# Kernel tuning notes

Hardware: AMD Instinct MI355X
Metric: run time of the kernel (lower is better)

Reference implementation:

```python
import jax, jax.numpy as jnp
from jax import lax
import numpy as np

D_MODEL = 1024
BATCH = 8
SEQ = 2048
DEPTH = 2

SB_HEADS = 8
SB_HEAD_DIM = 64
SB_WIDTH = SB_HEADS * SB_HEAD_DIM
SB_BLOCK = 128
SSD_WIDTH = D_MODEL
SSD_HEAD_DIM = 64
SSD_HEADS = SSD_WIDTH // SSD_HEAD_DIM
SSD_GROUPS = 2
SSD_STATE = 64
SSD_CONV = 4
SSD_CHUNK = 128
SSD_CONV_CH = SSD_WIDTH + 2 * SSD_GROUPS * SSD_STATE
RW_HEAD_DIM = 64
RW_WIDTH = D_MODEL // 2
RW_HEADS = RW_WIDTH // RW_HEAD_DIM
RW_DECAY_RANK = 64
RW_ICLR_RANK = 64
N_BRANCH = 3
SB_COLS = 4 * SB_WIDTH
SSD_COLS = SSD_WIDTH + SSD_CONV_CH + SSD_HEADS
RW_COLS = 4 * RW_WIDTH + RW_DECAY_RANK + RW_ICLR_RANK
GATE_COLS = N_BRANCH * D_MODEL
N_IN = SB_COLS + SSD_COLS + RW_COLS + GATE_COLS
RMS_EPS = 1e-6
GN_EPS = 64e-5


def _split(x, sizes):
    idx = np.cumsum(sizes)[:-1].tolist()
    return jnp.split(x, idx, axis=-1)


def rms_norm(x, g):
    xf = x.astype(jnp.float32)
    y = xf * lax.rsqrt(jnp.mean(xf * xf, axis=-1, keepdims=True) + RMS_EPS)
    return (y * g.astype(jnp.float32)).astype(x.dtype)


def stick_breaking_attention(q, k, v):
    b, s, h, dh = q.shape
    scale = dh ** -0.5
    outs = []
    for i in range(s // SB_BLOCK):
        q0 = i * SB_BLOCK
        end = q0 + SB_BLOCK
        qb, kb, vb = q[:, q0:end], k[:, :end], v[:, :end]
        z = jnp.einsum('bqhd,bkhd->bhqk', qb, kb).astype(jnp.float32) * scale
        t_idx = q0 + jnp.arange(SB_BLOCK)
        s_idx = jnp.arange(end)
        mask = s_idx[None, :] < t_idx[:, None]
        log_beta = jax.nn.log_sigmoid(z)
        log_keep = jnp.where(mask, jax.nn.log_sigmoid(-z), 0.0)
        after = lax.cumsum(log_keep, axis=3, reverse=True) - log_keep
        att = jnp.where(mask, jnp.exp(log_beta + after), 0.0)
        outs.append(jnp.einsum('bhqk,bkhd->bqhd', att.astype(v.dtype), vb))
    return jnp.concatenate(outs, axis=1).reshape(b, s, h * dh)


def causal_depthwise_conv(x, w, bias):
    kw, ch = w.shape
    y = lax.conv_general_dilated(x, w[:, None, :], window_strides=(1,), padding=[(kw - 1, 0)],
                                 dimension_numbers=('NWC', 'WIO', 'NWC'), feature_group_count=ch)
    return y + bias


def segsum(a):
    t = a.shape[-1]
    rep = jnp.broadcast_to(a[..., None], a.shape + (t,))
    strict = jnp.tril(jnp.ones((t, t), dtype=bool), -1)
    cs = jnp.cumsum(jnp.where(strict, rep, 0), axis=-2)
    return jnp.where(jnp.tril(jnp.ones((t, t), dtype=bool)), cs, -jnp.inf)


def ssd_mixer(xbc_raw, dt_raw, conv_w, conv_b, dt_bias, a_log, d_skip):
    b, s, _ = xbc_raw.shape
    c, l, g = s // SSD_CHUNK, SSD_CHUNK, SSD_GROUPS
    j, p, n = SSD_HEADS // SSD_GROUPS, SSD_HEAD_DIM, SSD_STATE
    xbc = jax.nn.silu(causal_depthwise_conv(xbc_raw, conv_w, conv_b))
    xs, bm, cm = _split(xbc, [SSD_WIDTH, g * n, g * n])
    xs = xs.reshape(b, c, l, g, j, p)
    bm = bm.reshape(b, c, l, g, n)
    cm = cm.reshape(b, c, l, g, n)
    dt = jax.nn.softplus(dt_raw + dt_bias).reshape(b, c, l, g, j)
    a_head = -jnp.exp(a_log).reshape(g, j)
    da = jnp.moveaxis(dt * a_head, 2, -1)
    x_dt = xs * dt[..., None]
    a_cs = jnp.cumsum(da, axis=-1)
    decay_in = jnp.exp(segsum(da))
    cb = jnp.einsum('bclgn,bcsgn->bcgls', cm, bm)
    y_diag = jnp.einsum('bcgls,bcgjls,bcsgjp->bclgjp', cb, decay_in, x_dt)
    decay_states = jnp.exp(a_cs[..., -1:] - a_cs)
    states = jnp.einsum('bclgn,bcgjl,bclgjp->bcgjpn', bm, decay_states, x_dt)
    last = jnp.pad(jnp.moveaxis(a_cs[..., -1], 1, -1), [(0, 0), (0, 0), (0, 0), (1, 0)])
    decay_chunk = jnp.exp(segsum(last))
    states_p = jnp.concatenate([jnp.zeros_like(states[:, :1]), states], axis=1)
    new_states = jnp.einsum('bgjzc,bcgjpn->bzgjpn', decay_chunk, states_p)
    prev_states = new_states[:, :-1]
    y_off = jnp.einsum('bclgn,bcgjpn,bcgjl->bclgjp', cm, prev_states, jnp.exp(a_cs))
    y = y_diag + y_off + xs * d_skip.reshape(g, j)[:, :, None]
    return y.reshape(b, s, SSD_WIDTH)


def _rwkv7_step(state, inp):
    r_t, w_t, k_t, v_t, kk_t, a_t = inp
    sa = jnp.einsum('bhij,bhj->bhi', state, -kk_t)
    state = (state * w_t[:, :, None, :] + sa[..., None] * (kk_t * a_t)[:, :, None, :]
             + v_t[..., None] * k_t[:, :, None, :])
    y_t = jnp.einsum('bhij,bhj->bhi', state, r_t)
    return state, y_t


def rwkv7_mixer(slab, mu, w0, w_up, a0, a_up, k_k, k_a, r_k, ln_g, ln_b):
    b, s, _ = slab.shape
    hh, nn = RW_HEADS, RW_HEAD_DIM
    prev = jnp.pad(slab[:, :-1], [(0, 0), (1, 0), (0, 0)])
    mixed = slab + (prev - slab) * mu
    r, k, v, gate, w_lo, a_lo = _split(mixed, [RW_WIDTH] * 4 + [RW_DECAY_RANK, RW_ICLR_RANK])
    w = -jax.nn.softplus(-(w0 + jnp.tanh(w_lo) @ w_up)) - 0.5
    decay = jnp.exp(-jnp.exp(w.astype(jnp.float32)))
    a = jax.nn.sigmoid(a0 + a_lo @ a_up)
    kk = (k * k_k).reshape(b, s, hh, nn).astype(jnp.float32)
    kk = kk / jnp.maximum(jnp.sqrt(jnp.sum(kk * kk, axis=-1, keepdims=True)), 1e-12)
    k = k * (1 + (a - 1) * k_a)
    heads = lambda t: t.reshape(b, s, hh, nn).astype(jnp.float32)
    r4, k4, v4, a4, w4 = heads(r), heads(k), heads(v), heads(a), heads(decay)
    seq_first = lambda t: jnp.moveaxis(t, 1, 0)
    state0 = jnp.zeros((b, hh, nn, nn), jnp.float32)
    _, ys = lax.scan(_rwkv7_step, state0,
                     (seq_first(r4), seq_first(w4), seq_first(k4), seq_first(v4), seq_first(kk), seq_first(a4)))
    y = jnp.moveaxis(ys, 0, 1)
    mean = jnp.mean(y, axis=-1, keepdims=True)
    var = jnp.mean(jnp.square(y - mean), axis=-1, keepdims=True)
    y = ((y - mean) * lax.rsqrt(var + GN_EPS)).reshape(b, s, RW_WIDTH) * ln_g + ln_b
    bonus = jnp.sum(r4 * k4 * r_k, axis=-1, keepdims=True) * v4
    y = y + bonus.reshape(b, s, RW_WIDTH)
    return y.astype(slab.dtype), gate


def hybrid_layer(x, norm_g, w_in, conv_w, conv_b, dt_bias, a_log, d_skip, ssd_norm_g,
                 rw_mu, rw_w0, rw_w_up, rw_a0, rw_a_up, rw_k_k, rw_k_a, rw_r_k, rw_ln_g, rw_ln_b,
                 w_out_sb, w_out_ssd, w_out_rw, w_o):
    b, s, _ = x.shape
    h = rms_norm(x, norm_g)
    proj = h @ w_in
    sb_cols, ssd_cols, rw_cols, gate_cols = _split(proj, [SB_COLS, SSD_COLS, RW_COLS, GATE_COLS])
    q, k, v, sb_gate = _split(sb_cols, [SB_WIDTH] * 4)
    shp = (b, s, SB_HEADS, SB_HEAD_DIM)
    y_sb = stick_breaking_attention(q.reshape(shp), k.reshape(shp), v.reshape(shp)) * jax.nn.silu(sb_gate)
    z, xbc, dt_raw = _split(ssd_cols, [SSD_WIDTH, SSD_CONV_CH, SSD_HEADS])
    y_ssd = ssd_mixer(xbc, dt_raw, conv_w, conv_b, dt_bias, a_log, d_skip)
    y_ssd = rms_norm(y_ssd * jax.nn.silu(z), ssd_norm_g)
    y_rw, rw_gate = rwkv7_mixer(rw_cols, rw_mu, rw_w0, rw_w_up, rw_a0, rw_a_up, rw_k_k, rw_k_a,
                                rw_r_k, rw_ln_g, rw_ln_b)
    y_rw = y_rw * jax.nn.silu(rw_gate)
    g_sb, g_ssd, g_rw = _split(jax.nn.sigmoid(gate_cols), [D_MODEL] * N_BRANCH)
    merged = g_sb * (y_sb @ w_out_sb) + g_ssd * (y_ssd @ w_out_ssd) + g_rw * (y_rw @ w_out_rw)
    return x + merged @ w_o


def setup_inputs(seed: int = 0) -> dict:
    key = jax.random.key(seed)
    ks = jax.random.split(key, 24)
    f32 = jnp.float32
    nrm = lambda k, shp, sc: jax.random.normal(k, shp, f32) * sc
    dt0 = jnp.exp(jax.random.uniform(ks[5], (DEPTH, SSD_HEADS), f32, np.log(1e-3), np.log(1e-1)))
    return {
        "x": nrm(ks[0], (BATCH, SEQ, D_MODEL), 1.0),
        "norm_g": 1.0 + nrm(ks[1], (DEPTH, D_MODEL), 0.02),
        "w_in": nrm(ks[2], (DEPTH, D_MODEL, N_IN), D_MODEL ** -0.5),
        "conv_w": nrm(ks[3], (DEPTH, SSD_CONV, SSD_CONV_CH), SSD_CONV ** -0.5),
        "conv_b": nrm(ks[4], (DEPTH, SSD_CONV_CH), 0.02),
        "dt_bias": dt0 + jnp.log(-jnp.expm1(-dt0)),
        "a_log": jnp.log(jax.random.uniform(ks[6], (DEPTH, SSD_HEADS), f32, 1.0, 16.0)),
        "d_skip": 1.0 + nrm(ks[7], (DEPTH, SSD_HEADS), 0.02),
        "ssd_norm_g": 1.0 + nrm(ks[8], (DEPTH, SSD_WIDTH), 0.02),
        "rw_mu": jax.random.uniform(ks[9], (DEPTH, RW_COLS), f32, 0.0, 1.0),
        "rw_w0": jax.random.uniform(ks[10], (DEPTH, RW_WIDTH), f32, -6.0, -1.0),
        "rw_w_up": nrm(ks[11], (DEPTH, RW_DECAY_RANK, RW_WIDTH), 0.1),
        "rw_a0": nrm(ks[12], (DEPTH, RW_WIDTH), 0.1),
        "rw_a_up": nrm(ks[13], (DEPTH, RW_ICLR_RANK, RW_WIDTH), 0.1),
        "rw_k_k": 0.85 + nrm(ks[14], (DEPTH, RW_WIDTH), 0.02),
        "rw_k_a": 1.0 + nrm(ks[15], (DEPTH, RW_WIDTH), 0.02),
        "rw_r_k": nrm(ks[16], (DEPTH, RW_HEADS, RW_HEAD_DIM), 0.1),
        "rw_ln_g": 1.0 + nrm(ks[17], (DEPTH, RW_WIDTH), 0.02),
        "rw_ln_b": nrm(ks[18], (DEPTH, RW_WIDTH), 0.02),
        "w_out_sb": nrm(ks[19], (DEPTH, SB_WIDTH, D_MODEL), SB_WIDTH ** -0.5),
        "w_out_ssd": nrm(ks[20], (DEPTH, SSD_WIDTH, D_MODEL), SSD_WIDTH ** -0.5),
        "w_out_rw": nrm(ks[21], (DEPTH, RW_WIDTH, D_MODEL), RW_WIDTH ** -0.5),
        "w_o": nrm(ks[22], (DEPTH, D_MODEL, D_MODEL), D_MODEL ** -0.5),
        "final_g": 1.0 + nrm(ks[23], (D_MODEL,), 0.02),
    }


def reference(x, norm_g, w_in, conv_w, conv_b, dt_bias, a_log, d_skip, ssd_norm_g,
              rw_mu, rw_w0, rw_w_up, rw_a0, rw_a_up, rw_k_k, rw_k_a, rw_r_k, rw_ln_g, rw_ln_b,
              w_out_sb, w_out_ssd, w_out_rw, w_o, final_g):
    for i in range(DEPTH):
        x = hybrid_layer(x, norm_g[i], w_in[i], conv_w[i], conv_b[i], dt_bias[i], a_log[i], d_skip[i],
                         ssd_norm_g[i], rw_mu[i], rw_w0[i], rw_w_up[i], rw_a0[i], rw_a_up[i], rw_k_k[i],
                         rw_k_a[i], rw_r_k[i], rw_ln_g[i], rw_ln_b[i], w_out_sb[i], w_out_ssd[i],
                         w_out_rw[i], w_o[i])
    return rms_norm(x, final_g)
```

## Files before the change

kernel.hip:

```cpp
#include <hip/hip_runtime.h>
#include <hip/hip_cooperative_groups.h>
#include <cstdio>
namespace cg = cooperative_groups;

#define LAS __attribute__((address_space(3)))
typedef unsigned short bf16_t;
typedef short bf16x8 __attribute__((ext_vector_type(8)));
typedef float f32x4 __attribute__((ext_vector_type(4)));
typedef unsigned u32x4 __attribute__((ext_vector_type(4)));
typedef unsigned u32x2 __attribute__((ext_vector_type(2)));

constexpr int TOK = 16384, SEQ = 2048, DM = 1024, NIN = 9616;
constexpr int LDP = 7680;
constexpr int C_Q = 0, C_K = 512, C_V = 1024, C_SBG = 1536, C_Z = 2048, C_XBC = 3072, C_RW = 4352, C_DT = 6528, C_H = 6656;
constexpr int C_M = 0, C_G = 3072, C_YRW = 4352;
constexpr int R_GATE = 6656, R_SB = 9728, R_SSD = 10752, R_RWO = 11776, R_WO = 12800, WT_ROWS = 13824;
constexpr size_t OFF_P = 0, SZ_P = (size_t)TOK * LDP * 2;
constexpr size_t OFF_WT = OFF_P + SZ_P, SZ_WT = (size_t)WT_ROWS * 1024 * 2;
constexpr size_t OFF_YRAW = OFF_WT + SZ_WT, SZ_YRAW = (size_t)TOK * 512 * 2;
constexpr size_t OFF_SSQ = OFF_YRAW + SZ_YRAW, SZ_SSQ = (size_t)TOK * 32 * 4;
constexpr size_t OFF_RSTD = OFF_SSQ + SZ_SSQ, SZ_RSTD = (size_t)TOK * 4;
constexpr size_t OFF_BONUS = OFF_RSTD + SZ_RSTD, SZ_BONUS = (size_t)TOK * 8 * 4;
constexpr size_t OFF_BAR = OFF_BONUS + SZ_BONUS, SZ_BAR = 16384;
constexpr size_t OFF_BCC = OFF_BAR + SZ_BAR, SZ_BCC = (size_t)TOK * 256 * 2;
// ... 330 lines not shown
                f32x4 s4 = (f32x4){0.f, 0.f, 0.f, 0.f};
                s4 = __builtin_amdgcn_mfma_f32_16x16x32_bf16(k0, qf0, s4, 0, 0, 0);
                s4 = __builtin_amdgcn_mfma_f32_16x16x32_bf16(k1, qf1, s4, 0, 0, 0);
#pragma unroll
                for (int r = 0; r < 4; ++r) { const float z = s4[r] * 0.125f; const bool mk = (kt * 64 + 16 * sub + 4 * g + r) < t;
                    const float l = fminf(z, 0.f) - 0.69314718f * __builtin_amdgcn_logf(1.f + __expf(-fabsf(z)));
                    lb[sub][r] = mk ? l : -1e30f; lk[sub][r] = mk ? (l - z) : 0.f; }
            }
            bf16x8 hi[2];
#pragma unroll
            for (int ks = 0; ks < 2; ++ks) {
                unsigned hw[4];
#pragma unroll
                for (int w2 = 0; w2 < 4; ++w2) { const int sub = 2 * ks + (w2 >> 1), r0 = (w2 & 1) * 2; const float a0 = lk[sub][r0], a1 = lk[sub][r0 + 1];
                    hw[w2] = cvt_pk_bf16(a0, a1); }
                u32x4 hv = (u32x4){hw[0], hw[1], hw[2], hw[3]};
                hi[ks] = __builtin_bit_cast(bf16x8, hv);
            }
            f32x4 aft[4];
#pragma unroll
            for (int a = 0; a < 4; ++a) { f32x4 c = (f32x4){0.f, 0.f, 0.f, 0.f};
#pragma unroll
                for (int ks = 0; ks < 2; ++ks) c = __builtin_amdgcn_mfma_f32_16x16x32_bf16(TT[a][ks], hi[ks], c, 0, 0, 0);
                aft[a] = c; }
            float tot = aft[0][0] + lk[0][0];
            tot = __shfl(tot, lq);
            bf16x8 pf[2];
#pragma unroll
            for (int ks = 0; ks < 2; ++ks) { unsigned pw[4];
#pragma unroll
                for (int w2 = 0; w2 < 4; ++w2) { const int sub = 2 * ks + (w2 >> 1), r0 = (w2 & 1) * 2;
                    const float e0 = __expf(lb[sub][r0] + aft[sub][r0] + R), e1 = __expf(lb[sub][r0 + 1] + aft[sub][r0 + 1] + R);
                    pw[w2] = cvt_pk_bf16(e0, e1); }
                u32x4 pv = (u32x4){pw[0], pw[1], pw[2], pw[3]}; pf[ks] = __builtin_bit_cast(bf16x8, pv); }
            R += tot;
#pragma unroll
            for (int ds = 0; ds < 4; ++ds)
#pragma unroll
                for (int ks = 0; ks < 2; ++ks) { const bf16_t* vp = Vt + (16 * ds + lq) * 68 + 32 * ks + 4 * g;
                    const u32x2 v0 = *(const u32x2*)vp, v1 = *(const u32x2*)(vp + 16);
                    u32x4 vv = (u32x4){v0.x, v0.y, v1.x, v1.y};
                    o[ds] = __builtin_amdgcn_mfma_f32_16x16x32_bf16(__builtin_bit_cast(bf16x8, vv), pf[ks], o[ds], 0, 0, 0); }
        }
        if (__any(R > -104.f) && lane == 0) flg[f1] = 1;
        if (kt > 0) stage_write(shm + (cur ^ 1) * ABUF, kvn, vvn);
        cur ^= 1; ++itn;
    }
#pragma unroll
    for (int ds = 0; ds < 4; ++ds) { bf16_t* gp = P + (rowbase + t) * LDP + C_SBG + h * 64 + 16 * ds + 4 * g;
        const u32x2 gv = *(const u32x2*)gp;
        u32x2 ov; ov.x = cvt_pk_bf16(o[ds][0] * siluf_(bf_lo(gv.x)), o[ds][1] * siluf_(bf_hi(gv.x))); ov.y = cvt_pk_bf16(o[ds][2] * siluf_(bf_lo(gv.y)), o[ds][3] * siluf_(bf_hi(gv.y)));
        *(u32x2*)gp = ov; }
    __syncthreads();
}

__device__ __forceinline__ void bc_prepass(const Params& p, int layer, int blk, int nblk) {
    const bf16_t* P = (const bf16_t*)(p.ws + OFF_P); bf16_t* BCc = (bf16_t*)(p.ws + OFF_BCC);
    const float* cw = p.in[3] + (size_t)layer * 4 * 1280; const float* cb = p.in[4] + layer * 1280;
    const int gt = blk * 512 + opaque_tid(), gs = nblk * 512;
    const int c = (gt & 63) * 4, chn = 1024 + c;
    const f32x4 bias = *(const f32x4*)(cb + chn);
    f32x4 w[4];
#pragma unroll
    for (int k = 0; k < 4; ++k) w[k] = *(const f32x4*)(cw + k * 1280 + chn);
    for (int idx0 = gt; idx0 < TOK * 64; idx0 += 4 * gs) {
        u32x2 xv[4][4]; bool ok[4];
#pragma unroll
        for (int u = 0; u < 4; ++u) { const int idx = idx0 + u * gs; ok[u] = idx < TOK * 64; const int tok = ok[u] ? (idx >> 6) : 0; const int t = tok & (SEQ - 1);
            const bf16_t* xp = P + (size_t)tok * LDP + C_XBC + chn;
#pragma unroll
            for (int k = 0; k < 4; ++k) { const int ts = t - 3 + k; const unsigned xm = ts >= 0 ? 0xFFFFFFFFu : 0u;
                u32x2 x = *(const u32x2*)(xp + (ptrdiff_t)(ts >= 0 ? k - 3 : 0) * LDP); x.x &= xm; x.y &= xm; xv[u][k] = x; } }
#pragma unroll
        for (int u = 0; u < 4; ++u) { const int idx = idx0 + u * gs; const int tok = ok[u] ? (idx >> 6) : 0;
            f32x4 a = bias;
#pragma unroll
            for (int k = 0; k < 4; ++k) { a[0] += w[k][0] * bf_lo(xv[u][k].x); a[1] += w[k][1] * bf_hi(xv[u][k].x); a[2] += w[k][2] * bf_lo(xv[u][k].y); a[3] += w[k][3] * bf_hi(xv[u][k].y); }
            u32x2 o; o.x = cvt_pk_bf16(siluf_(a[0]), siluf_(a[1])); o.y = cvt_pk_bf16(siluf_(a[2]), siluf_(a[3]));
            if (ok[u]) *(u32x2*)(BCc + (size_t)tok * 256 + c) = o; }
    }
}

__device__ __forceinline__ void ssd_item(const Params& p, int layer, unsigned char* shm, int item) {
    const int ph = item & 1, hh = (item >> 1) & 15, b = item >> 5, grp = hh >> 3;
    bf16_t* P = (bf16_t*)(p.ws + OFF_P); float* SSQ = (float*)(p.ws + OFF_SSQ);
    const int tid = opaque_tid(), wave = tid >> 6, lane = tid & 63, lq = lane & 15, g = lane >> 4;
    const size_t rowbase = (size_t)b * SEQ;
    const float* cw = p.in[3] + (size_t)layer * 4 * 1280; const float* cb = p.in[4] + layer * 1280;
    const float dtb = p.in[5][layer * 16 + hh], Aneg = -__expf(p.in[6][layer * 16 + hh]), Dsk = p.in[7][layer * 16 + hh];
    float* XS = (float*)shm;
    float* YS = XS + 2048;
    float* DTs = YS + 2048;
    float* ACS = DTs + 64;
    bf16_t* Cb = (bf16_t*)(ACS + 64);
    bf16_t* Bb = Cb + 64 * 72;
    bf16_t* BT = Bb + 64 * 72;
    bf16_t* Mx = BT + 64 * 72;
    bf16_t* XT = Mx + 64 * 72;
    bf16_t* XwT = XT + 32 * 72;
    bf16_t* SbT = XwT + 32 * 72;
    f32x4 Sacc = (f32x4){0.f, 0.f, 0.f, 0.f};
    const bf16_t* BCc = (const bf16_t*)(p.ws + OFF_BCC);
    const int x_tt = tid >> 3, x_c = (tid & 7) * 4, x_chn = hh * 64 + ph * 32 + x_c;
    const int bc_q = tid & 7;
    const f32x4 xbias = *(const f32x4*)(cb + x_chn);
    f32x4 xw[4];
#pragma unroll
    for (int k = 0; k < 4; ++k) xw[k] = *(const f32x4*)(cw + k * 1280 + x_chn);
    u32x2 sx[4]; u32x4 bc0, bc1; bf16_t sdt = 0;
    auto ssd_load = [&](int tb) {
        const int t = tb + x_tt;
        const bf16_t* xp = P + (rowbase + t) * LDP + C_XBC + x_chn;
#pragma unroll
        for (int k = 0; k < 4; ++k) { const int ts = t - 3 + k; const unsigned xm = ts >= 0 ? 0xFFFFFFFFu : 0u;
            u32x2 xv = *(const u32x2*)(xp + (ptrdiff_t)(ts >= 0 ? k - 3 : 0) * LDP); xv.x &= xm; xv.y &= xm; sx[k] = xv; }
        const bf16_t* bp = BCc + (rowbase + t) * 256 + (bc_q < 4 ? grp * 64 + bc_q * 16 : 128 + grp * 64 + (bc_q - 4) * 16);
        bc0 = *(const u32x4*)bp; bc1 = *(const u32x4*)(bp + 8);
        if (tid < 64) sdt = P[(rowbase + tb + tid) * LDP + C_DT + hh];
    };
    ssd_load(0);
    for (int ch = 0; ch < SEQ / 64; ++ch) {
        const int t0 = ch * 64;
        __syncthreads();
        const int o_tt = tid >> 3, o_p4 = (tid & 7) * 4;
        bf16_t* zp = P + (rowbase + t0 + o_tt) * LDP + C_Z + hh * 64 + ph * 32 + o_p4;
        const u32x2 zv = *(const u32x2*)zp;
        { f32x4 a = xbias;
#pragma unroll
            for (int k = 0; k < 4; ++k) { a[0] += xw[k][0] * bf_lo(sx[k].x); a[1] += xw[k][1] * bf_hi(sx[k].x); a[2] += xw[k][2] * bf_lo(sx[k].y); a[3] += xw[k][3] * bf_hi(sx[k].y); }
            a[0] = siluf_(a[0]); a[1] = siluf_(a[1]); a[2] = siluf_(a[2]); a[3] = siluf_(a[3]);
            const unsigned q0 = cvt_pk_bf16(a[0], a[1]), q1 = cvt_pk_bf16(a[2], a[3]); const int tt = x_tt, c = x_c;
            *(f32x4*)(XS + tt * 32 + c) = a;
            XT[(c + 0) * 72 + tt] = (bf16_t)(q0 & 0xFFFF); XT[(c + 1) * 72 + tt] = (bf16_t)(q0 >> 16); XT[(c + 2) * 72 + tt] = (bf16_t)(q1 & 0xFFFF); XT[(c + 3) * 72 + tt] = (bf16_t)(q1 >> 16);
            if (bc_q < 4) { const int n = bc_q * 16; *(u32x4*)(Bb + tt * 72 + n) = bc0; *(u32x4*)(Bb + tt * 72 + n + 8) = bc1;
                const unsigned wv[8] = {bc0.x, bc0.y, bc0.z, bc0.w, bc1.x, bc1.y, bc1.z, bc1.w};
#pragma unroll
                for (int e = 0; e < 8; ++e) { BT[(n + 2 * e) * 72 + tt] = (bf16_t)(wv[e] & 0xFFFF); BT[(n + 2 * e + 1) * 72 + tt] = (bf16_t)(wv[e] >> 16); } }
            else { const int n = (bc_q - 4) * 16; *(u32x4*)(Cb + tt * 72 + n) = bc0; *(u32x4*)(Cb + tt * 72 + n + 8) = bc1; } }
        if (tid < 64) { const float dt = softplusf_(bf2f(sdt) + dtb); DTs[tid] = dt;
            float x = dt * Aneg;
#pragma unroll
            for (int o = 1; o < 64; o <<= 1) { const float v = __shfl_up(x, o); if (lane >= o) x += v; }
            ACS[tid] = x; }
        if (ch + 1 < SEQ / 64) ssd_load(t0 + 64);
        __syncthreads();
        const float acsL = ACS[63];
        { const int pp = tid >> 4, s4 = (tid & 15) * 4; float v[4];
#pragma unroll
            for (int e = 0; e < 4; ++e) { const int sidx = s4 + e; v[e] = XS[sidx * 32 + pp] * DTs[sidx] * __expf(acsL - ACS[sidx]); }
            *(u32x2*)(XwT + pp * 72 + s4) = (u32x2){cvt_pk_bf16(v[0], v[1]), cvt_pk_bf16(v[2], v[3])}; }
        { const int pi = wave >> 2, ni = wave & 3;
#pragma unroll
            for (int r = 0; r < 4; ++r) SbT[(16 * pi + 4 * g + r) * 72 + 16 * ni + lq] = (bf16_t)(cvt_pk_bf16(Sacc[r], 0.f) & 0xFFFF); }
        { const int ti = wave >> 1;
#pragma unroll
            for (int sj = 0; sj < 2; ++sj) { const int si = 2 * (wave & 1) + sj;
                f32x4 acc = (f32x4){0.f, 0.f, 0.f, 0.f};
                if (si <= ti) {
                    const bf16_t* ap = Cb + (16 * ti + lq) * 72 + 8 * g; const bf16_t* bp = Bb + (16 * si + lq) * 72 + 8 * g;
                    acc = __builtin_amdgcn_mfma_f32_16x16x32_bf16(*(const bf16x8*)ap, *(const bf16x8*)bp, acc, 0, 0, 0);
                    acc = __builtin_amdgcn_mfma_f32_16x16x32_bf16(*(const bf16x8*)(ap + 32), *(const bf16x8*)(bp + 32), acc, 0, 0, 0);
                }
                const int sidx = 16 * si + lq; const float as = ACS[sidx], ds = DTs[sidx];
#pragma unroll
                for (int r = 0; r < 4; ++r) { const int t = 16 * ti + 4 * g + r; const float val = (sidx <= t) ? acc[r] * __expf(ACS[t] - as) * ds : 0.f;
                    Mx[t * 72 + sidx] = (bf16_t)(cvt_pk_bf16(val, 0.f) & 0xFFFF); } } }
        __syncthreads();
        { const int ti = wave >> 1, pi = wave & 1;
            const bf16_t* ap = Mx + (16 * ti + lq) * 72 + 8 * g; const bf16_t* bp = XT + (16 * pi + lq) * 72 + 8 * g;
            const bf16_t* cp = Cb + (16 * ti + lq) * 72 + 8 * g; const bf16_t* sp = SbT + (16 * pi + lq) * 72 + 8 * g;
            f32x4 a1 = (f32x4){0.f, 0.f, 0.f, 0.f}, a2 = (f32x4){0.f, 0.f, 0.f, 0.f};
            a1 = __builtin_amdgcn_mfma_f32_16x16x32_bf16(*(const bf16x8*)ap, *(const bf16x8*)bp, a1, 0, 0, 0);
            a1 = __builtin_amdgcn_mfma_f32_16x16x32_bf16(*(const bf16x8*)(ap + 32), *(const bf16x8*)(bp + 32), a1, 0, 0, 0);
            a2 = __builtin_amdgcn_mfma_f32_16x16x32_bf16(*(const bf16x8*)cp, *(const bf16x8*)sp, a2, 0, 0, 0);
            a2 = __builtin_amdgcn_mfma_f32_16x16x32_bf16(*(const bf16x8*)(cp + 32), *(const bf16x8*)(sp + 32), a2, 0, 0, 0);
#pragma unroll
            for (int r = 0; r < 4; ++r) { const int t = 16 * ti + 4 * g + r, pc = 16 * pi + lq;
                YS[t * 32 + pc] = a1[r] + __expf(ACS[t]) * a2[r] + Dsk * XS[t * 32 + pc]; } }
        { const int pi = wave >> 2, ni = wave & 3; const float dl = __expf(acsL);
            Sacc = Sacc * dl;
            const bf16_t* ap = XwT + (16 * pi + lq) * 72 + 8 * g; const bf16_t* bp = BT + (16 * ni + lq) * 72 + 8 * g;
            Sacc = __builtin_amdgcn_mfma_f32_16x16x32_bf16(*(const bf16x8*)ap, *(const bf16x8*)bp, Sacc, 0, 0, 0);
            Sacc = __builtin_amdgcn_mfma_f32_16x16x32_bf16(*(const bf16x8*)(ap + 32), *(const bf16x8*)(bp + 32), Sacc, 0, 0, 0); }
        __syncthreads();
        { const int tt = o_tt, p4 = o_p4; const f32x4 y4 = *(const f32x4*)(YS + tt * 32 + p4);
            const float u0 = y4[0] * siluf_(bf_lo(zv.x)), u1 = y4[1] * siluf_(bf_hi(zv.x)), u2 = y4[2] * siluf_(bf_lo(zv.y)), u3 = y4[3] * siluf_(bf_hi(zv.y));
            u32x2 ov; ov.x = cvt_pk_bf16(u0, u1); ov.y = cvt_pk_bf16(u2, u3); *(u32x2*)zp = ov;
            float q = u0 * u0 + u1 * u1 + u2 * u2 + u3 * u3;
            q += __shfl_xor(q, 1); q += __shfl_xor(q, 2); q += __shfl_xor(q, 4);
            if ((tid & 7) == 0) SSQ[(rowbase + t0 + tt) * 32 + hh * 2 + ph] = q; }
    }
    __syncthreads();
}

__device__ __forceinline__ float fast_tanh(float x) { return 1.f - 2.f * __builtin_amdgcn_rcpf(1.f + __expf(2.f * x)); }
__device__ __forceinline__ void pbar4(LAS volatile unsigned* cnt, unsigned& tgt, int lane) {
    tgt += 4u;
    asm volatile("s_waitcnt lgkmcnt(0)" ::: "memory");
    if (lane == 0) __hip_atomic_fetch_add((LAS unsigned*)cnt, 1u, __ATOMIC_RELAXED, __HIP_MEMORY_SCOPE_WORKGROUP);
    while (*cnt < tgt) __builtin_amdgcn_s_sleep(1);
    asm volatile("" ::: "memory");
}
__device__ __forceinline__ void rwkv_item(const Params& p, int layer, unsigned char* shm, int item) {
    const int half = item & 1, h = (item >> 1) & 7, b = item >> 4;
    bf16_t* P = (bf16_t*)(p.ws + OFF_P); bf16_t* YRAW = (bf16_t*)(p.ws + OFF_YRAW); float* BONUS = (float*)(p.ws + OFF_BONUS);
    const int tid = opaque_tid(), wave = tid >> 6, lane = tid & 63, lq = lane & 15, g = lane >> 4;
    const size_t rowbase = (size_t)b * SEQ;
    const float* mu = p.in[9] + layer * 2176;
    const float* w0 = p.in[10] + layer * 512; const float* wup = p.in[11] + (size_t)layer * 64 * 512;
    const float* a0 = p.in[12] + layer * 512; const float* aup = p.in[13] + (size_t)layer * 64 * 512;
    const float* kkp = p.in[14] + layer * 512; const float* kap = p.in[15] + layer * 512; const float* rkp = p.in[16] + layer * 512;
    constexpr int SETF = 6 * 2048;
    float* SET0 = (float*)shm;
    float* AA = SET0 + 2 * SETF;
    float* Yb = AA + 2048;
    bf16_t* WLb = (bf16_t*)(Yb + 2048);
    bf16_t* ALb = WLb + 32 * 72;
    LAS volatile unsigned* pcnt = (LAS volatile unsigned*)((LAS unsigned char*)shm + (2 * SETF + 2048 + 2048) * 4 + 2 * 32 * 72 * 2);
    const int csub = wave & 3;
    bf16x8 bfr[2][2]; float lw0[2];
#pragma unroll
    for (int mat = 0; mat < 2; ++mat) { const float* up = (mat ? aup : wup) + h * 64 + csub * 16 + lq;
#pragma unroll
        for (int ks = 0; ks < 2; ++ks) { unsigned w[4];
#pragma unroll
            for (int e2 = 0; e2 < 4; ++e2) { const int m0 = 32 * ks + 8 * g + 2 * e2; w[e2] = cvt_pk_bf16(up[(size_t)m0 * 512], up[(size_t)(m0 + 1) * 512]); }
            u32x4 wv = (u32x4){w[0], w[1], w[2], w[3]}; bfr[mat][ks] = __builtin_bit_cast(bf16x8, wv); }
        lw0[mat] = (mat ? a0 : w0)[h * 64 + csub * 16 + lq]; }
    const int ej = (tid & 15) * 4;
    const f32x4 c_kk = *(const f32x4*)(kkp + h * 64 + ej), c_ka = *(const f32x4*)(kap + h * 64 + ej), c_rk = *(const f32x4*)(rkp + h * 64 + ej);
    const f32x4 mu_r = *(const f32x4*)(mu + h * 64 + ej), mu_k = *(const f32x4*)(mu + 512 + h * 64 + ej), mu_v = *(const f32x4*)(mu + 1024 + h * 64 + ej);
    const f32x4 mu_w = *(const f32x4*)(mu + 2048 + ej), mu_a = *(const f32x4*)(mu + 2112 + ej);
    f32x4 sA = (f32x4){0.f, 0.f, 0.f, 0.f}, sB = (f32x4){0.f, 0.f, 0.f, 0.f};
    const int irow = half * 32 + (wave & 3) * 8 + g * 2;
    unsigned ptgt = 0u;
    const int pm = tid - 256, e2t = pm >> 4;
    u32x2 cva[2][5], pva[2][5];
    auto rw_load = [&](int ch) {
#pragma unroll
        for (int ps = 0; ps < 2; ++ps) { const int tl = e2t + 16 * ps, t = ch * 32 + tl; const bf16_t* cur = P + (rowbase + t) * LDP + C_RW; const bool hp = t > 0; const bf16_t* prv = hp ? cur - LDP : cur;
#pragma unroll
            for (int i = 0; i < 5; ++i) { const int col = (i == 0 ? h * 64 : i == 1 ? 512 + h * 64 : i == 2 ? 1024 + h * 64 : i == 3 ? 2048 : 2112) + ej;
                cva[ps][i] = *(const u32x2*)(cur + col); pva[ps][i] = *(const u32x2*)(prv + col); } }
    };
    auto prep = [&](int ch, float* SET) {
        float* Rm = SET; float* Km = SET + 2048; float* Vm = SET + 4096; float* DEC = SET + 6144; float* KK = SET + 8192; float* BB = SET + 10240;
#pragma unroll
        for (int ps = 0; ps < 2; ++ps) { const int tl = e2t + 16 * ps, t = ch * 32 + tl; const unsigned pmask = t > 0 ? 0xFFFFFFFFu : 0u;
#pragma unroll
            for (int i = 0; i < 5; ++i) {
                const u32x2 cv = cva[ps][i]; u32x2 pv = pva[ps][i]; pv.x &= pmask; pv.y &= pmask;
                const f32x4 m4 = i == 0 ? mu_r : i == 1 ? mu_k : i == 2 ? mu_v : i == 3 ? mu_w : mu_a;
                float c[4] = {bf_lo(cv.x), bf_hi(cv.x), bf_lo(cv.y), bf_hi(cv.y)}; const float q[4] = {bf_lo(pv.x), bf_hi(pv.x), bf_lo(pv.y), bf_hi(pv.y)};
#pragma unroll
                for (int e = 0; e < 4; ++e) c[e] = c[e] + (q[e] - c[e]) * m4[e];
                if (i == 0) *(f32x4*)(Rm + tl * 64 + ej) = (f32x4){c[0], c[1], c[2], c[3]};
                else if (i == 1) *(f32x4*)(Km + tl * 64 + ej) = (f32x4){c[0], c[1], c[2], c[3]};
                else if (i == 2) *(f32x4*)(Vm + tl * 64 + ej) = (f32x4){c[0], c[1], c[2], c[3]};
                else if (i == 3) { u32x2 o; o.x = cvt_pk_bf16(fast_tanh(c[0]), fast_tanh(c[1])); o.y = cvt_pk_bf16(fast_tanh(c[2]), fast_tanh(c[3])); *(u32x2*)(WLb + tl * 72 + ej) = o; }
                else { u32x2 o; o.x = cvt_pk_bf16(c[0], c[1]); o.y = cvt_pk_bf16(c[2], c[3]); *(u32x2*)(ALb + tl * 72 + ej) = o; } } }
        if (ch + 1 < SEQ / 32) rw_load(ch + 1);
        pbar4(pcnt, ptgt, lane);
#pragma unroll
        for (int mat = 0; mat < 2; ++mat)
#pragma unroll
            for (int ts = 0; ts < 2; ++ts) { const bf16_t* ap = (mat ? ALb : WLb) + (16 * ts + lq) * 72 + 8 * g;
                const bf16x8 a0f = *(const bf16x8*)ap, a1f = *(const bf16x8*)(ap + 32);
                f32x4 c = (f32x4){0.f, 0.f, 0.f, 0.f};
                c = __builtin_amdgcn_mfma_f32_16x16x32_bf16(a0f, bfr[mat][0], c, 0, 0, 0);
                c = __builtin_amdgcn_mfma_f32_16x16x32_bf16(a1f, bfr[mat][1], c, 0, 0, 0);
#pragma unroll
                for (int r = 0; r < 4; ++r) { const int tt = 16 * ts + 4 * g + r; const float x = lw0[mat] + c[r];
                    if (mat == 0) DEC[tt * 64 + csub * 16 + lq] = __expf(-0.60653066f * sigmoidf_(x));
// ... 122 lines not shown
__device__ __forceinline__ unsigned xb_ld(unsigned* p)              { return __hip_atomic_load(p, __ATOMIC_RELAXED, __HIP_MEMORY_SCOPE_AGENT); }
__device__ __forceinline__ unsigned xb_add(unsigned* p, unsigned v) { return __hip_atomic_fetch_add(p, v, __ATOMIC_RELAXED, __HIP_MEMORY_SCOPE_AGENT); }
__device__ __forceinline__ unsigned xb_xcc_id() { return (unsigned)__builtin_amdgcn_s_getreg((3 << 11) | 20) & 0xFu; }
#define XB_SPIN(cond, bar) do { unsigned _sp = 0; while (cond) { __builtin_amdgcn_s_sleep(1); \
    if ((++_sp & 255u) == 0u) { if (xb_ld(&(bar)[XB_TMO])) break; if (_sp > XB_SPIN_CAP) { atomicAdd(&(bar)[XB_TMO], 1u); break; } } } } while (0)
struct XcdBarrier { unsigned* bar; unsigned x; volatile LAS unsigned* st; };
__device__ __forceinline__ XcdBarrier xcd_barrier_post(unsigned* bar, volatile LAS unsigned* st) {
    XcdBarrier b; b.bar = bar; b.x = xb_xcc_id(); b.st = st;
    if (threadIdx.x == 0) (void)xb_add(&bar[XB_XCNT(b.x)], 1u);
    return b;
}
__device__ __forceinline__ void xcd_barrier_complete(unsigned* bar, unsigned x, unsigned& nloc, unsigned& nx) {
    const unsigned G = gridDim.x * gridDim.y * gridDim.z;
    unsigned sum, cnt, mine, sp = 0u;
    for (;;) {
        sum = 0u; cnt = 0u; mine = 0u;
#pragma unroll
        for (unsigned j = 0; j < 16; ++j) { const unsigned c = xb_ld(&bar[XB_XCNT(j)]); sum += c; cnt += (c > 0u) ? 1u : 0u; mine = (j == x) ? c : mine; }
        if (sum == G) break;
        __builtin_amdgcn_s_sleep(1);
        if ((++sp & 255u) == 0u) { if (xb_ld(&bar[XB_TMO])) break; if (sp > XB_SPIN_CAP) { atomicAdd(&bar[XB_TMO], 1u); break; } }
    }
    nloc = mine > 0u ? mine : 1u; nx = cnt > 0u ? cnt : 1u;
}
__device__ __forceinline__ void xcd_barrier(const XcdBarrier& b) {
    asm volatile("s_waitcnt vmcnt(0)" ::: "memory");
    __syncthreads();
    if (threadIdx.x == 0) {
        unsigned* bar = b.bar;
        __builtin_amdgcn_s_waitcnt(0);
        unsigned nloc = b.st[0], nx = b.st[1];
        if (nloc == 0u) { xcd_barrier_complete(bar, b.x, nloc, nx); b.st[0] = nloc; b.st[1] = nx; }
        const unsigned old = xb_add(&bar[XB_XSUB(b.x)], 1u);
        const unsigned gen = old / nloc;
        if (old + 1u == (gen + 1u) * nloc) {
            __builtin_amdgcn_fence(__ATOMIC_RELEASE, "agent");
            asm volatile("s_waitcnt vmcnt(0)" ::: "memory");
            const unsigned og = xb_add(&bar[XB_TOP], 1u);
            const unsigned tg = og / nx;
            if (og + 1u == (tg + 1u) * nx) xb_add(&bar[XB_TOPGEN], 1u);
            else XB_SPIN(xb_ld(&bar[XB_TOPGEN]) == tg, bar);
            __builtin_amdgcn_fence(__ATOMIC_ACQUIRE, "agent");
            xb_add(&bar[XB_XGEN(b.x)], 1u);
            asm volatile("s_waitcnt vmcnt(0)" ::: "memory");
        } else {
            XB_SPIN(xb_ld(&bar[XB_XGEN(b.x)]) == gen, bar);
            __builtin_amdgcn_fence(__ATOMIC_ACQUIRE, "agent");
            asm volatile("s_waitcnt vmcnt(0)" ::: "memory");
        }
    }
    __syncthreads();
}

#define GSYNC() xcd_barrier(xb)
__global__ void __launch_bounds__(512, 2) mega(Params p) {
    extern __shared__ __attribute__((aligned(16))) unsigned char shm[];
    cg::grid_group grid = cg::this_grid();
    volatile LAS unsigned* xst = (volatile LAS unsigned*)((LAS unsigned char*)shm + LDS_BYTES - 16);
    if (threadIdx.x == 0) { xst[0] = 0u; xst[1] = 0u; }
    __syncthreads();
    const XcdBarrier xb = xcd_barrier_post((unsigned*)(p.ws + OFF_BAR), xst);
    const char* Pc = (const char*)(p.ws + OFF_P); const char* WTc = (const char*)(p.ws + OFF_WT);
    bf16_t* P = (bf16_t*)(p.ws + OFF_P);
    const int G = gridDim.x, c = blockIdx.x;
    for (int layer = 0; layer < 2; ++layer) {
        phase0(p, layer, shm);
        if (layer == 0) grid.sync(); else GSYNC();
        { SchedInproj S{Pc, WTc, G, c}; EpiInproj E{P}; pg8::gemm_phase<true>((LAS unsigned char*)shm, S, E); }
        GSYNC();
        { const int Gh = G >> 1;
            constexpr int ATT_B = 896;
            if (c < Gh) { for (int it = c; it < 128; it += Gh) rwkv_item(p, layer, shm, it);
                for (int it = ATT_B + c; it < 1024; it += Gh) attn_item(p, shm, it); }
            else { const int c2 = c - Gh;
                bc_prepass(p, layer, c2, G - Gh);
                asm volatile("s_waitcnt vmcnt(0)" ::: "memory");
                __syncthreads();
                if (threadIdx.x == 0) { unsigned* cw_ = (unsigned*)(p.ws + OFF_BAR) + 3520; const unsigned need = (unsigned)(G - Gh) * (unsigned)(layer + 1);
                    __builtin_amdgcn_fence(__ATOMIC_RELEASE, "agent"); asm volatile("s_waitcnt vmcnt(0)" ::: "memory");
                    (void)xb_add(cw_, 1u);
                    unsigned sp_ = 0; while (xb_ld(cw_) < need) { __builtin_amdgcn_s_sleep(2); if (++sp_ > (1u << 22)) break; }
                    __builtin_amdgcn_fence(__ATOMIC_ACQUIRE, "agent"); asm volatile("s_waitcnt vmcnt(0)" ::: "memory"); }
                __syncthreads();
                for (int it = c2; it < 256; it += Gh) ssd_item(p, layer, shm, it);
                for (int it = c2; it < ATT_B; it += Gh) attn_item(p, shm, it); } }
        GSYNC();
        rw_post(p, layer);
        GSYNC();
        { SchedC1 S{Pc, WTc, G, c}; EpiC1 E{P, (const float*)(p.ws + OFF_RSTD)}; pg8::gemm_phase<true>((LAS unsigned char*)shm, S, E); }
        GSYNC();
        { SchedOut S{Pc, WTc, G, c}; EpiOut E{layer == 0 ? p.in[0] : p.out, p.out}; pg8::gemm_phase<false>((LAS unsigned char*)shm, S, E); }
        GSYNC();
    }
    { const int tid = opaque_tid(), wave = tid >> 6, lane = tid & 63; const float* fg = p.in[23];
        for (int row = blockIdx.x * 8 + wave; row < TOK; row += gridDim.x * 8) { float* xr = p.out + (size_t)row * DM;
            f32x4 v[4]; float ss = 0.f;
#pragma unroll
            for (int i = 0; i < 4; ++i) { v[i] = *(const f32x4*)(xr + i * 256 + lane * 4); ss += v[i][0] * v[i][0] + v[i][1] * v[i][1] + v[i][2] * v[i][2] + v[i][3] * v[i][3]; }
            ss = wave_sum(ss);
            const float rs = rsqrtf(ss * (1.f / DM) + 1e-6f);
#pragma unroll
            for (int i = 0; i < 4; ++i) { const f32x4 g = *(const f32x4*)(fg + i * 256 + lane * 4); *(f32x4*)(xr + i * 256 + lane * 4) = v[i] * rs * g; } } }
}

extern "C" void kernel_launch(void* const* d_in, const int* in_sizes, int n_in, void* d_out, int out_size, void* d_ws, size_t ws_size, hipStream_t stream) {
    static int grid_blocks = 0;
    if (grid_blocks == 0) {
        if (n_in != 24 || out_size != TOK * DM || ws_size < WS_NEED) { fprintf(stderr, "kernel_launch: unexpected shapes (n_in %d out %d ws %zu need %zu)\n", n_in, out_size, ws_size, (size_t)WS_NEED); grid_blocks = -1; return; }
        int dev = 0, cus = 0, per_cu = 0;
        hipGetDevice(&dev);
        hipDeviceGetAttribute(&cus, hipDeviceAttributeMultiprocessorCount, dev);
        hipFuncSetAttribute((const void*)mega, hipFuncAttributeMaxDynamicSharedMemorySize, LDS_BYTES);
        hipOccupancyMaxActiveBlocksPerMultiprocessor(&per_cu, (const void*)mega, 512, LDS_BYTES);
        if (per_cu < 1) { fprintf(stderr, "kernel_launch: occupancy query says %d blocks per CU\n", per_cu); grid_blocks = -1; return; }
        if (per_cu > 1) per_cu = 1;
        grid_blocks = cus * per_cu;
        grid_blocks &= ~7;
    }
    if (grid_blocks < 0) return;
    Params p{};
    for (int i = 0; i < 24; ++i) p.in[i] = (const float*)d_in[i];
    p.out = (float*)d_out; p.ws = (unsigned char*)d_ws;
    (void)hipMemsetAsync((unsigned char*)d_ws + OFF_BAR, 0, SZ_BAR, stream);
    void* args[] = {&p};
    hipError_t e = hipLaunchCooperativeKernel((const void*)mega, dim3(grid_blocks), dim3(512), args, LDS_BYTES, stream);
    if (e != hipSuccess) fprintf(stderr, "cooperative launch failed: %s (grid %d)\n", hipGetErrorString(e), grid_blocks);
}
```

Baseline: 1.909 ms.

## Process full 64-wide SSD head per work item instead of two half-heads

Each SSD work item now covers all 64 head channels of one (batch, head) pair instead of splitting the head into two 32-channel halves. The C·B mask matrix, decay cumsum, B/C loads and transposes are built once per chunk and reused across both channel halves, where before they were computed twice. The cost is twice the per-item work, more shared memory and registers, and half as many items (128) to spread over the cooperative grid, which may hurt load balance. The SSQ second slot is written as zero so downstream sums stay correct.

Result: faster. 1.824 ms (-4.5%).

```diff
diff --git a/kernel.hip b/kernel.hip
--- a/kernel.hip
+++ b/kernel.hip
@@ -436,38 +436,40 @@
 }
 
 __device__ __forceinline__ void ssd_item(const Params& p, int layer, unsigned char* shm, int item) {
-    const int ph = item & 1, hh = (item >> 1) & 15, b = item >> 5, grp = hh >> 3;
+    const int hh = item & 15, b = item >> 4, grp = hh >> 3;
     bf16_t* P = (bf16_t*)(p.ws + OFF_P); float* SSQ = (float*)(p.ws + OFF_SSQ);
     const int tid = opaque_tid(), wave = tid >> 6, lane = tid & 63, lq = lane & 15, g = lane >> 4;
     const size_t rowbase = (size_t)b * SEQ;
     const float* cw = p.in[3] + (size_t)layer * 4 * 1280; const float* cb = p.in[4] + layer * 1280;
     const float dtb = p.in[5][layer * 16 + hh], Aneg = -__expf(p.in[6][layer * 16 + hh]), Dsk = p.in[7][layer * 16 + hh];
     float* XS = (float*)shm;
-    float* YS = XS + 2048;
-    float* DTs = YS + 2048;
+    float* YS = XS + 4096;
+    float* DTs = YS + 4096;
     float* ACS = DTs + 64;
     bf16_t* Cb = (bf16_t*)(ACS + 64);
     bf16_t* Bb = Cb + 64 * 72;
     bf16_t* BT = Bb + 64 * 72;
     bf16_t* Mx = BT + 64 * 72;
     bf16_t* XT = Mx + 64 * 72;
-    bf16_t* XwT = XT + 32 * 72;
-    bf16_t* SbT = XwT + 32 * 72;
-    f32x4 Sacc = (f32x4){0.f, 0.f, 0.f, 0.f};
+    bf16_t* XwT = XT + 64 * 72;
+    bf16_t* SbT = XwT + 64 * 72;
+    f32x4 Sacc[2] = {(f32x4){0.f, 0.f, 0.f, 0.f}, (f32x4){0.f, 0.f, 0.f, 0.f}};
     const bf16_t* BCc = (const bf16_t*)(p.ws + OFF_BCC);
-    const int x_tt = tid >> 3, x_c = (tid & 7) * 4, x_chn = hh * 64 + ph * 32 + x_c;
+    const int x_tt = tid >> 3, x_c = (tid & 7) * 4;
     const int bc_q = tid & 7;
-    const f32x4 xbias = *(const f32x4*)(cb + x_chn);
-    f32x4 xw[4];
-#pragma unroll
-    for (int k = 0; k < 4; ++k) xw[k] = *(const f32x4*)(cw + k * 1280 + x_chn);
-    u32x2 sx[4]; u32x4 bc0, bc1; bf16_t sdt = 0;
+    f32x4 xbias[2], xw[2][4];
+#pragma unroll
+    for (int h2 = 0; h2 < 2; ++h2) { const int chn = hh * 64 + x_c + 32 * h2; xbias[h2] = *(const f32x4*)(cb + chn);
+#pragma unroll
+        for (int k = 0; k < 4; ++k) xw[h2][k] = *(const f32x4*)(cw + k * 1280 + chn); }
+    u32x2 sx[2][4]; u32x4 bc0, bc1; bf16_t sdt = 0;
     auto ssd_load = [&](int tb) {
         const int t = tb + x_tt;
-        const bf16_t* xp = P + (rowbase + t) * LDP + C_XBC + x_chn;
-#pragma unroll
-        for (int k = 0; k < 4; ++k) { const int ts = t - 3 + k; const unsigned xm = ts >= 0 ? 0xFFFFFFFFu : 0u;
-            u32x2 xv = *(const u32x2*)(xp + (ptrdiff_t)(ts >= 0 ? k - 3 : 0) * LDP); xv.x &= xm; xv.y &= xm; sx[k] = xv; }
+#pragma unroll
+        for (int h2 = 0; h2 < 2; ++h2) { const bf16_t* xp = P + (rowbase + t) * LDP + C_XBC + hh * 64 + x_c + 32 * h2;
+#pragma unroll
+            for (int k = 0; k < 4; ++k) { const int ts = t - 3 + k; const unsigned xm = ts >= 0 ? 0xFFFFFFFFu : 0u;
+                u32x2 xv = *(const u32x2*)(xp + (ptrdiff_t)(ts >= 0 ? k - 3 : 0) * LDP); xv.x &= xm; xv.y &= xm; sx[h2][k] = xv; } }
         const bf16_t* bp = BCc + (rowbase + t) * 256 + (bc_q < 4 ? grp * 64 + bc_q * 16 : 128 + grp * 64 + (bc_q - 4) * 16);
         bc0 = *(const u32x4*)bp; bc1 = *(const u32x4*)(bp + 8);
         if (tid < 64) sdt = P[(rowbase + tb + tid) * LDP + C_DT + hh];
@@ -476,16 +478,18 @@
     for (int ch = 0; ch < SEQ / 64; ++ch) {
         const int t0 = ch * 64;
         __syncthreads();
-        const int o_tt = tid >> 3, o_p4 = (tid & 7) * 4;
-        bf16_t* zp = P + (rowbase + t0 + o_tt) * LDP + C_Z + hh * 64 + ph * 32 + o_p4;
-        const u32x2 zv = *(const u32x2*)zp;
-        { f32x4 a = xbias;
-#pragma unroll
-            for (int k = 0; k < 4; ++k) { a[0] += xw[k][0] * bf_lo(sx[k].x); a[1] += xw[k][1] * bf_hi(sx[k].x); a[2] += xw[k][2] * bf_lo(sx[k].y); a[3] += xw[k][3] * bf_hi(sx[k].y); }
+        const int o_tt = tid >> 3, o_p8 = (tid & 7) * 8;
+        bf16_t* zp = P + (rowbase + t0 + o_tt) * LDP + C_Z + hh * 64 + o_p8;
+        const u32x4 zv = *(const u32x4*)zp;
+#pragma unroll
+        for (int h2 = 0; h2 < 2; ++h2) { f32x4 a = xbias[h2];
+#pragma unroll
+            for (int k = 0; k < 4; ++k) { a[0] += xw[h2][k][0] * bf_lo(sx[h2][k].x); a[1] += xw[h2][k][1] * bf_hi(sx[h2][k].x); a[2] += xw[h2][k][2] * bf_lo(sx[h2][k].y); a[3] += xw[h2][k][3] * bf_hi(sx[h2][k].y); }
             a[0] = siluf_(a[0]); a[1] = siluf_(a[1]); a[2] = siluf_(a[2]); a[3] = siluf_(a[3]);
-            const unsigned q0 = cvt_pk_bf16(a[0], a[1]), q1 = cvt_pk_bf16(a[2], a[3]); const int tt = x_tt, c = x_c;
-            *(f32x4*)(XS + tt * 32 + c) = a;
-            XT[(c + 0) * 72 + tt] = (bf16_t)(q0 & 0xFFFF); XT[(c + 1) * 72 + tt] = (bf16_t)(q0 >> 16); XT[(c + 2) * 72 + tt] = (bf16_t)(q1 & 0xFFFF); XT[(c + 3) * 72 + tt] = (bf16_t)(q1 >> 16);
+            const unsigned q0 = cvt_pk_bf16(a[0], a[1]), q1 = cvt_pk_bf16(a[2], a[3]); const int tt = x_tt, c = x_c + 32 * h2;
+            *(f32x4*)(XS + tt * 64 + c) = a;
+            XT[(c + 0) * 72 + tt] = (bf16_t)(q0 & 0xFFFF); XT[(c + 1) * 72 + tt] = (bf16_t)(q0 >> 16); XT[(c + 2) * 72 + tt] = (bf16_t)(q1 & 0xFFFF); XT[(c + 3) * 72 + tt] = (bf16_t)(q1 >> 16); }
+        { const int tt = x_tt;
             if (bc_q < 4) { const int n = bc_q * 16; *(u32x4*)(Bb + tt * 72 + n) = bc0; *(u32x4*)(Bb + tt * 72 + n + 8) = bc1;
                 const unsigned wv[8] = {bc0.x, bc0.y, bc0.z, bc0.w, bc1.x, bc1.y, bc1.z, bc1.w};
 #pragma unroll
@@ -499,13 +503,15 @@
         if (ch + 1 < SEQ / 64) ssd_load(t0 + 64);
         __syncthreads();
         const float acsL = ACS[63];
-        { const int pp = tid >> 4, s4 = (tid & 15) * 4; float v[4];
-#pragma unroll
-            for (int e = 0; e < 4; ++e) { const int sidx = s4 + e; v[e] = XS[sidx * 32 + pp] * DTs[sidx] * __expf(acsL - ACS[sidx]); }
+#pragma unroll
+        for (int h2 = 0; h2 < 2; ++h2) { const int pp = (tid >> 4) + 32 * h2, s4 = (tid & 15) * 4; float v[4];
+#pragma unroll
+            for (int e = 0; e < 4; ++e) { const int sidx = s4 + e; v[e] = XS[sidx * 64 + pp] * DTs[sidx] * __expf(acsL - ACS[sidx]); }
             *(u32x2*)(XwT + pp * 72 + s4) = (u32x2){cvt_pk_bf16(v[0], v[1]), cvt_pk_bf16(v[2], v[3])}; }
-        { const int pi = wave >> 2, ni = wave & 3;
-#pragma unroll
-            for (int r = 0; r < 4; ++r) SbT[(16 * pi + 4 * g + r) * 72 + 16 * ni + lq] = (bf16_t)(cvt_pk_bf16(Sacc[r], 0.f) & 0xFFFF); }
+#pragma unroll
+        for (int h2 = 0; h2 < 2; ++h2) { const int pi = (wave >> 2) + 2 * h2, ni = wave & 3;
+#pragma unroll
+            for (int r = 0; r < 4; ++r) SbT[(16 * pi + 4 * g + r) * 72 + 16 * ni + lq] = (bf16_t)(cvt_pk_bf16(Sacc[h2][r], 0.f) & 0xFFFF); }
         { const int ti = wave >> 1;
 #pragma unroll
             for (int sj = 0; sj < 2; ++sj) { const int si = 2 * (wave & 1) + sj;
@@ -520,29 +526,37 @@
                 for (int r = 0; r < 4; ++r) { const int t = 16 * ti + 4 * g + r; const float val = (sidx <= t) ? acc[r] * __expf(ACS[t] - as) * ds : 0.f;
                     Mx[t * 72 + sidx] = (bf16_t)(cvt_pk_bf16(val, 0.f) & 0xFFFF); } } }
         __syncthreads();
-        { const int ti = wave >> 1, pi = wave & 1;
-            const bf16_t* ap = Mx + (16 * ti + lq) * 72 + 8 * g; const bf16_t* bp = XT + (16 * pi + lq) * 72 + 8 * g;
-            const bf16_t* cp = Cb + (16 * ti + lq) * 72 + 8 * g; const bf16_t* sp = SbT + (16 * pi + lq) * 72 + 8 * g;
-            f32x4 a1 = (f32x4){0.f, 0.f, 0.f, 0.f}, a2 = (f32x4){0.f, 0.f, 0.f, 0.f};
-            a1 = __builtin_amdgcn_mfma_f32_16x16x32_bf16(*(const bf16x8*)ap, *(const bf16x8*)bp, a1, 0, 0, 0);
-            a1 = __builtin_amdgcn_mfma_f32_16x16x32_bf16(*(const bf16x8*)(ap + 32), *(const bf16x8*)(bp + 32), a1, 0, 0, 0);
-            a2 = __builtin_amdgcn_mfma_f32_16x16x32_bf16(*(const bf16x8*)cp, *(const bf16x8*)sp, a2, 0, 0, 0);
-            a2 = __builtin_amdgcn_mfma_f32_16x16x32_bf16(*(const bf16x8*)(cp + 32), *(const bf16x8*)(sp + 32), a2, 0, 0, 0);
-#pragma unroll
-            for (int r = 0; r < 4; ++r) { const int t = 16 * ti + 4 * g + r, pc = 16 * pi + lq;
-                YS[t * 32 + pc] = a1[r] + __expf(ACS[t]) * a2[r] + Dsk * XS[t * 32 + pc]; } }
-        { const int pi = wave >> 2, ni = wave & 3; const float dl = __expf(acsL);
-            Sacc = Sacc * dl;
-            const bf16_t* ap = XwT + (16 * pi + lq) * 72 + 8 * g; const bf16_t* bp = BT + (16 * ni + lq) * 72 + 8 * g;
-            Sacc = __builtin_amdgcn_mfma_f32_16x16x32_bf16(*(const bf16x8*)ap, *(const bf16x8*)bp, Sacc, 0, 0, 0);
-            Sacc = __builtin_amdgcn_mfma_f32_16x16x32_bf16(*(const bf16x8*)(ap + 32), *(const bf16x8*)(bp + 32), Sacc, 0, 0, 0); }
+        { const int ti = wave >> 1;
+            const bf16_t* ap = Mx + (16 * ti + lq) * 72 + 8 * g; const bf16_t* cp = Cb + (16 * ti + lq) * 72 + 8 * g;
+            const bf16x8 mf0 = *(const bf16x8*)ap, mf1 = *(const bf16x8*)(ap + 32), cf0 = *(const bf16x8*)cp, cf1 = *(const bf16x8*)(cp + 32);
+#pragma unroll
+            for (int h2 = 0; h2 < 2; ++h2) { const int pi = (wave & 1) + 2 * h2;
+                const bf16_t* bp = XT + (16 * pi + lq) * 72 + 8 * g; const bf16_t* sp = SbT + (16 * pi + lq) * 72 + 8 * g;
+                f32x4 a1 = (f32x4){0.f, 0.f, 0.f, 0.f}, a2 = (f32x4){0.f, 0.f, 0.f, 0.f};
+                a1 = __builtin_amdgcn_mfma_f32_16x16x32_bf16(mf0, *(const bf16x8*)bp, a1, 0, 0, 0);
+                a1 = __builtin_amdgcn_mfma_f32_16x16x32_bf16(mf1, *(const bf16x8*)(bp + 32), a1, 0, 0, 0);
+                a2 = __builtin_amdgcn_mfma_f32_16x16x32_bf16(cf0, *(const bf16x8*)sp, a2, 0, 0, 0);
+                a2 = __builtin_amdgcn_mfma_f32_16x16x32_bf16(cf1, *(const bf16x8*)(sp + 32), a2, 0, 0, 0);
+#pragma unroll
+                for (int r = 0; r < 4; ++r) { const int t = 16 * ti + 4 * g + r, pc = 16 * pi + lq;
+                    YS[t * 64 + pc] = a1[r] + __expf(ACS[t]) * a2[r] + Dsk * XS[t * 64 + pc]; } } }
+        { const int ni = wave & 3; const float dl = __expf(acsL);
+            const bf16_t* bp = BT + (16 * ni + lq) * 72 + 8 * g; const bf16x8 bf0 = *(const bf16x8*)bp, bf1 = *(const bf16x8*)(bp + 32);
+#pragma unroll
+            for (int h2 = 0; h2 < 2; ++h2) { const int pi = (wave >> 2) + 2 * h2;
+                const bf16_t* ap = XwT + (16 * pi + lq) * 72 + 8 * g;
+                f32x4 sa = Sacc[h2] * dl;
+                sa = __builtin_amdgcn_mfma_f32_16x16x32_bf16(*(const bf16x8*)ap, bf0, sa, 0, 0, 0);
+                sa = __builtin_amdgcn_mfma_f32_16x16x32_bf16(*(const bf16x8*)(ap + 32), bf1, sa, 0, 0, 0);
+                Sacc[h2] = sa; } }
         __syncthreads();
-        { const int tt = o_tt, p4 = o_p4; const f32x4 y4 = *(const f32x4*)(YS + tt * 32 + p4);
-            const float u0 = y4[0] * siluf_(bf_lo(zv.x)), u1 = y4[1] * siluf_(bf_hi(zv.x)), u2 = y4[2] * siluf_(bf_lo(zv.y)), u3 = y4[3] * siluf_(bf_hi(zv.y));
-            u32x2 ov; ov.x = cvt_pk_bf16(u0, u1); ov.y = cvt_pk_bf16(u2, u3); *(u32x2*)zp = ov;
-            float q = u0 * u0 + u1 * u1 + u2 * u2 + u3 * u3;
+        { const int tt = o_tt, p8 = o_p8; const f32x4 ya = *(const f32x4*)(YS + tt * 64 + p8), yb = *(const f32x4*)(YS + tt * 64 + p8 + 4);
+            const float u0 = ya[0] * siluf_(bf_lo(zv.x)), u1 = ya[1] * siluf_(bf_hi(zv.x)), u2 = ya[2] * siluf_(bf_lo(zv.y)), u3 = ya[3] * siluf_(bf_hi(zv.y));
+            const float u4 = yb[0] * siluf_(bf_lo(zv.z)), u5 = yb[1] * siluf_(bf_hi(zv.z)), u6 = yb[2] * siluf_(bf_lo(zv.w)), u7 = yb[3] * siluf_(bf_hi(zv.w));
+            u32x4 ov; ov.x = cvt_pk_bf16(u0, u1); ov.y = cvt_pk_bf16(u2, u3); ov.z = cvt_pk_bf16(u4, u5); ov.w = cvt_pk_bf16(u6, u7); *(u32x4*)zp = ov;
+            float q = (u0 * u0 + u1 * u1) + (u2 * u2 + u3 * u3) + (u4 * u4 + u5 * u5) + (u6 * u6 + u7 * u7);
             q += __shfl_xor(q, 1); q += __shfl_xor(q, 2); q += __shfl_xor(q, 4);
-            if ((tid & 7) == 0) SSQ[(rowbase + t0 + tt) * 32 + hh * 2 + ph] = q; }
+            if ((tid & 7) == 0) { SSQ[(rowbase + t0 + tt) * 32 + hh * 2] = q; SSQ[(rowbase + t0 + tt) * 32 + hh * 2 + 1] = 0.f; } }
     }
     __syncthreads();
 }
@@ -831,7 +845,7 @@
                     unsigned sp_ = 0; while (xb_ld(cw_) < need) { __builtin_amdgcn_s_sleep(2); if (++sp_ > (1u << 22)) break; }
                     __builtin_amdgcn_fence(__ATOMIC_ACQUIRE, "agent"); asm volatile("s_waitcnt vmcnt(0)" ::: "memory"); }
                 __syncthreads();
-                for (int it = c2; it < 256; it += Gh) ssd_item(p, layer, shm, it);
+                for (int it = c2; it < 128; it += Gh) ssd_item(p, layer, shm, it);
                 for (int it = c2; it < ATT_B; it += Gh) attn_item(p, shm, it); } }
         GSYNC();
         rw_post(p, layer);
```
